# Optimization experiments

Measured on AMD Instinct MI355X. Metric: run time of the kernel, lower is better.

Reference implementation:

```python
import math
import jax, jax.numpy as jnp
from jax import lax

D_MODEL = 1024
BATCH = 8
SEQ = 2048
DEPTH = 4
DEC_BATCH = 16
DEC_SEQ = 32
PAST_LEN = 4096

CHUNK = 64
Q_BLOCK = 128
N_A_LAYERS = DEPTH // 2
N_B_LAYERS = DEPTH - N_A_LAYERS
MIX_IN = 3 * D_MODEL // 4
MEM_HEADS = 4
MEM_HEAD_DIM = 64
MEM_WIDTH = MEM_HEADS * MEM_HEAD_DIM
N_MEM = 256
SSM_GROUP = 16
SSM_GROUPS = MIX_IN // SSM_GROUP
SSM_STATE = 64
MLA_HEADS = 12
NOPE_DIM = 64
ROPE_DIM = 32
V_DIM = 64
KV_LORA = 256
Q_LORA = MIX_IN
ROPE_BASE = 10000.0
MLA_SCALE = (NOPE_DIM + ROPE_DIM) ** -0.5
MEM_SCALE = MEM_HEAD_DIM ** -0.5
D_FF = 2816
CONV_W = 3
EPS = 1e-6
NEG_INF = -1e30


def rms_norm(x, g):
    xf = x.astype(jnp.float32)
    y = xf * lax.rsqrt(jnp.mean(xf * xf, axis=-1, keepdims=True) + EPS)
    return (y * g.astype(jnp.float32)).astype(x.dtype)


def rope_angles(pos):
    inv_freq = 1.0 / (ROPE_BASE ** (jnp.arange(0, ROPE_DIM, 2, dtype=jnp.float32) / ROPE_DIM))
    ang = pos.astype(jnp.float32)[:, None] * inv_freq[None, :]
    return jnp.cos(ang), jnp.sin(ang)


def apply_rope(x, cos, sin):
    shape = (cos.shape[0],) + (1,) * (x.ndim - 3) + (cos.shape[1],)
    c, s = cos.reshape(shape), sin.reshape(shape)
    xf = x.astype(jnp.float32)
    half = ROPE_DIM // 2
    x1, x2 = xf[..., :half], xf[..., half:]
    return jnp.concatenate([x1 * c - x2 * s, x2 * c + x1 * s], axis=-1).astype(x.dtype)


def conv_ffn(x, ctx, w_in, conv_w, conv_b, w_out):
    u = x @ w_in
    L = u.shape[1]
    padded = jnp.concatenate([ctx.astype(u.dtype), u], axis=1)
    y = sum((padded[:, k:k + L] * conv_w[k] for k in range(CONV_W)), conv_b)
    a, g = jnp.split(y, 2, axis=-1)
    return (jax.nn.silu(g) * a) @ w_out, padded[:, L:]


def _complex_affine_combine(e1, e2):
    a1r, a1i, b1r, b1i = e1
    a2r, a2i, b2r, b2i = e2
    return (a2r * a1r - a2i * a1i, a2r * a1i + a2i * a1r,
            a2r * b1r - a2i * b1i + b2r, a2r * b1i + a2i * b1r + b2i)


def s5_mixer(u, h0_re, h0_im, a_re, a_im, log_dt, b_re, b_im, c_re, c_im, d_skip, w_glu, b_glu):
    f32 = jnp.float32
    Bsz, L, _ = u.shape
    a_re, a_im = a_re.astype(f32), a_im.astype(f32)
    dt = jnp.exp(log_dt.astype(f32))[:, None]
    mag = jnp.exp(a_re * dt)
    lam_re, lam_im = mag * jnp.cos(a_im * dt), mag * jnp.sin(a_im * dt)
    den = a_re * a_re + a_im * a_im
    x_re = lam_re - 1.0
    f_re = (x_re * a_re + lam_im * a_im) / den
    f_im = (lam_im * a_re - x_re * a_im) / den
    b_re, b_im = b_re.astype(f32), b_im.astype(f32)
    bb_re = f_re[..., None] * b_re - f_im[..., None] * b_im
    bb_im = f_re[..., None] * b_im + f_im[..., None] * b_re
    ug = u.astype(f32).reshape(Bsz, L, SSM_GROUPS, SSM_GROUP)
    bu_re = jnp.einsum('blgc,gnc->blgn', ug, bb_re)
    bu_im = jnp.einsum('blgc,gnc->blgn', ug, bb_im)
    if h0_re is not None:
        h0_re, h0_im = h0_re.astype(f32), h0_im.astype(f32)
        bu_re = bu_re.at[:, 0].add(lam_re * h0_re - lam_im * h0_im)
        bu_im = bu_im.at[:, 0].add(lam_re * h0_im + lam_im * h0_re)
    lam_re_t = jnp.broadcast_to(lam_re, (1, L) + lam_re.shape)
    lam_im_t = jnp.broadcast_to(lam_im, (1, L) + lam_im.shape)
    _, _, h_re, h_im = lax.associative_scan(
        _complex_affine_combine, (lam_re_t, lam_im_t, bu_re, bu_im), axis=1)
    y = (jnp.einsum('blgn,gcn->blgc', h_re, c_re.astype(f32))
         - jnp.einsum('blgn,gcn->blgc', h_im, c_im.astype(f32)))
    y = y.reshape(Bsz, L, MIX_IN) + d_skip.astype(f32) * u.astype(f32)
    y = jax.nn.gelu(y).astype(u.dtype)
    out = y * jax.nn.sigmoid(y @ w_glu + b_glu)
    return out, h_re[:, -1], h_im[:, -1]


def memory_kv(mem, mem_norm_g, w_mem_kv, mem_k_norm_g):
    Bsz, M, _ = mem.shape
    m = rms_norm(mem[None], mem_norm_g[:, None, None, :])
    kv = jnp.einsum('lbmd,ldk->lbmk', m, w_mem_kv)
    k, v = jnp.split(kv, 2, axis=-1)
    k = rms_norm(k.reshape(DEPTH, Bsz, M, MEM_HEADS, MEM_HEAD_DIM), mem_k_norm_g[:, None, None, None, :])
    return k, v.reshape(DEPTH, Bsz, M, MEM_HEADS, MEM_HEAD_DIM)


def memory_attend(q, k, v):
    s = jnp.einsum('bqhd,bkhd->bhqk', q, k, preferred_element_type=jnp.float32) * MEM_SCALE
    p = jax.nn.softmax(s, axis=-1).astype(v.dtype)
    return jnp.einsum('bhqk,bkhd->bqhd', p, v)


def mla_attend(q_nope, q_rope, k_nope, k_rope, v, q_chunk, k_chunk):
    s = (jnp.einsum('bqhd,bkhd->bhqk', q_nope, k_nope, preferred_element_type=jnp.float32)
         + jnp.einsum('bqhd,bkd->bhqk', q_rope, k_rope, preferred_element_type=jnp.float32)) * MLA_SCALE
    s = jnp.where(k_chunk[None, :] <= q_chunk[:, None], s, NEG_INF)
    p = jax.nn.softmax(s, axis=-1).astype(v.dtype)
    return jnp.einsum('bhqk,bkhd->bqhd', p, v)


def mla_attention(q_nope, q_rope, k_nope, k_rope, v, q_pos, k_pos):
    q_chunk, k_chunk = q_pos // CHUNK, k_pos // CHUNK
    Bsz, L = q_nope.shape[:2]
    if L % Q_BLOCK != 0:
        return mla_attend(q_nope, q_rope, k_nope, k_rope, v, q_chunk, k_chunk)
    nb = L // Q_BLOCK

    def to_blocks(t):
        return jnp.moveaxis(t.reshape((Bsz, nb, Q_BLOCK) + t.shape[2:]), 1, 0)

    def one_block(args):
        qn, qr, qc = args
        return mla_attend(qn, qr, k_nope, k_rope, v, qc, k_chunk)

    o = lax.map(one_block, (to_blocks(q_nope), to_blocks(q_rope), q_chunk.reshape(nb, Q_BLOCK)))
    return jnp.moveaxis(o, 0, 1).reshape(Bsz, L, MLA_HEADS, V_DIM)


def trunk(x, mem_k, mem_v, ssm_h0_re, ssm_h0_im, conv_ctx, past_latent, past_krope,
          norm_mix_g, w_mix_in, w_mix_out, norm_ffn_g, w_ffn_in, ffn_conv_w, ffn_conv_b, w_ffn_out,
          mem_q_norm_g,
          ssm_a_re, ssm_a_im, ssm_log_dt, ssm_b_re, ssm_b_im, ssm_c_re, ssm_c_im, ssm_d, w_glu, b_glu,
          kv_norm_g, w_dkv, latent_norm_g, krope_norm_g, w_uk, w_uv, k_nope_norm_g,
          q_latent_norm_g, w_uq, q_nope_norm_g, q_rope_norm_g):
    Bsz, L, _ = x.shape
    past = 0 if past_latent is None else past_latent.shape[1]
    q_pos = past + jnp.arange(L, dtype=jnp.int32)
    cos, sin = rope_angles(q_pos)
    if conv_ctx is None:
        conv_ctx = jnp.zeros((DEPTH, Bsz, CONV_W - 1, 2 * D_FF), x.dtype)
    h = x
    ssm_re_out, ssm_im_out, conv_out = [], [], []
    for layer in range(DEPTH):
        z = rms_norm(h, norm_mix_g[layer]) @ w_mix_in[layer]
        z_mix, z_mem = z[..., :MIX_IN], z[..., MIX_IN:]
        mq = rms_norm(z_mem.reshape(Bsz, L, MEM_HEADS, MEM_HEAD_DIM), mem_q_norm_g[layer])
        mem_out = memory_attend(mq, mem_k[layer], mem_v[layer]).reshape(Bsz, L, MEM_WIDTH)
        if layer < N_A_LAYERS:
            i = layer
            mix_out, hr, hi = s5_mixer(
                z_mix,
                None if ssm_h0_re is None else ssm_h0_re[i],
                None if ssm_h0_im is None else ssm_h0_im[i],
                ssm_a_re[i], ssm_a_im[i], ssm_log_dt[i], ssm_b_re[i], ssm_b_im[i],
                ssm_c_re[i], ssm_c_im[i], ssm_d[i], w_glu[i], b_glu[i])
            ssm_re_out.append(hr)
            ssm_im_out.append(hi)
        else:
            if layer == N_A_LAYERS:
                ckv = rms_norm(h, kv_norm_g) @ w_dkv
                new_latent = rms_norm(ckv[..., :KV_LORA], latent_norm_g)
                new_krope = apply_rope(rms_norm(ckv[..., KV_LORA:], krope_norm_g), cos, sin)
                if past_latent is None:
                    latent_all, krope_all = new_latent, new_krope
                else:
                    latent_all = jnp.concatenate([past_latent.astype(new_latent.dtype), new_latent], axis=1)
                    krope_all = jnp.concatenate([past_krope.astype(new_krope.dtype), new_krope], axis=1)
                Lk = latent_all.shape[1]
                k_pos = jnp.arange(Lk, dtype=jnp.int32)
                k_nope = rms_norm((latent_all @ w_uk).reshape(Bsz, Lk, MLA_HEADS, NOPE_DIM), k_nope_norm_g)
                v_all = (latent_all @ w_uv).reshape(Bsz, Lk, MLA_HEADS, V_DIM)
            j = layer - N_A_LAYERS
            q = (rms_norm(z_mix, q_latent_norm_g[j]) @ w_uq[j]).reshape(Bsz, L, MLA_HEADS, NOPE_DIM + ROPE_DIM)
            q_nope = rms_norm(q[..., :NOPE_DIM], q_nope_norm_g[j])
            q_rope = apply_rope(rms_norm(q[..., NOPE_DIM:], q_rope_norm_g[j]), cos, sin)
            mix_out = mla_attention(q_nope, q_rope, k_nope, krope_all, v_all, q_pos, k_pos).reshape(Bsz, L, MIX_IN)
        h = h + jnp.concatenate([mix_out, mem_out], axis=-1) @ w_mix_out[layer]
        f, ctx = conv_ffn(rms_norm(h, norm_ffn_g[layer]), conv_ctx[layer], w_ffn_in[layer],
                          ffn_conv_w[layer], ffn_conv_b[layer], w_ffn_out[layer])
        conv_out.append(ctx)
        h = h + f
    return h, new_latent, new_krope, jnp.stack(ssm_re_out), jnp.stack(ssm_im_out), jnp.stack(conv_out)


def setup_inputs(seed: int = 0) -> dict:
    key = jax.random.key(seed)
    ks = iter(jax.random.split(key, 64))
    f32 = jnp.float32

    def nrm(shape, scale=1.0):
        return scale * jax.random.normal(next(ks), shape, f32)

    def gain(shape):
        return 1.0 + nrm(shape, 0.05)

    D = D_MODEL
    inp = {}
    inp["x_prompt"] = nrm((BATCH, SEQ, D))
    inp["x_sample"] = nrm((DEC_BATCH, DEC_SEQ, D))
    inp["cache_mla_latent"] = nrm((DEC_BATCH, PAST_LEN, KV_LORA))
    inp["cache_mla_krope"] = nrm((DEC_BATCH, PAST_LEN, ROPE_DIM))
    inp["cache_mem_k"] = nrm((DEPTH, DEC_BATCH, N_MEM, MEM_HEADS, MEM_HEAD_DIM))
# ... rest of the reference not shown
```

## Files before the change

### kernel.hip

```cpp
#include <hip/hip_runtime.h>
#include <hip/hip_cooperative_groups.h>
#include <cstdio>
#include <cstdint>
namespace cg = cooperative_groups;

#define DI __device__ __forceinline__
#define LAS __attribute__((address_space(3)))
typedef unsigned short bf16_t;
typedef short bf16x8 __attribute__((ext_vector_type(8)));
typedef float f32x4 __attribute__((ext_vector_type(4)));
typedef float f32x2 __attribute__((ext_vector_type(2)));
typedef float f32x16 __attribute__((ext_vector_type(16)));
typedef unsigned u32x4 __attribute__((ext_vector_type(4)));
typedef unsigned u32x2 __attribute__((ext_vector_type(2)));
typedef __bf16 bfv2 __attribute__((ext_vector_type(2)));

constexpr int DM = 1024, SEQ = 2048, NB = 8, MP = NB * SEQ, DB = 16, DS = 32, MS = DB * DS, MT = MP + MS;
constexpr int PAST = 4096, LKS = PAST + DS;
constexpr int NLAT = MP + DB * LKS;
constexpr int SHALF = 8 * LKS;
constexpr int FF = 2816, FH = 1408;
constexpr int NMEM = 256;
constexpr float EPS = 1e-6f;
constexpr float LOG2E = 1.4426950408889634f;
// ... 514 lines not shown
}

struct AttnSrc {
    const bf16_t* kn; const bf16_t* kr; const bf16_t* vt; int ldv;
    const float* kf; const float* vf;
};
template <bool MLA>
DI void load_q(bf16x8 (&qf)[MLA ? 6 : 4], const bf16_t* qrow, const float* g_nope, const float* g_rope, float pos, float qscale, int hh) {
    float x[4][8]; float ss = 0.f;
#pragma unroll
    for (int s = 0; s < 4; ++s) { unpack8(*(const bf16x8*)(qrow + 16 * s + 8 * hh), x[s]);
#pragma unroll
        for (int j = 0; j < 8; ++j) ss += x[s][j] * x[s][j]; }
    ss += __shfl_xor(ss, 32);
    const float rn = __builtin_amdgcn_rsqf(ss * (1.f / 64.f) + EPS) * qscale;
#pragma unroll
    for (int s = 0; s < 4; ++s) { float o[8];
#pragma unroll
        for (int j = 0; j < 8; ++j) o[j] = x[s][j] * rn * g_nope[16 * s + 8 * hh + j];
        qf[s] = pack8(o); }
    if constexpr (MLA) {
        float x1[8], x2[8]; unpack8(*(const bf16x8*)(qrow + 64 + 8 * hh), x1); unpack8(*(const bf16x8*)(qrow + 80 + 8 * hh), x2);
        float s2 = 0.f;
#pragma unroll
        for (int j = 0; j < 8; ++j) s2 += x1[j] * x1[j] + x2[j] * x2[j];
        s2 += __shfl_xor(s2, 32);
        const float rr = __builtin_amdgcn_rsqf(s2 * (1.f / 32.f) + EPS);
        float o1[8], o2[8];
#pragma unroll
        for (int j = 0; j < 8; ++j) {
            const int i = 8 * hh + j;
            const float a1 = x1[j] * rr * g_rope[i], a2 = x2[j] * rr * g_rope[16 + i];
            const float invf = exp2f(-(float)i * 0.8304820237218406f);
            float sn, cs; sincos_ang(pos * invf, sn, cs);
            o1[j] = (a1 * cs - a2 * sn) * qscale; o2[j] = (a2 * cs + a1 * sn) * qscale;
        }
        qf[4] = pack8(o1); qf[5] = pack8(o2);
    }
}
template <bool MLA>
DI void attn_loadkv(const AttnSrc& S, int key0, bf16x8 (&kfr)[MLA ? 6 : 4], bf16x8 (&vfr)[2][2], int r, int hh) {
    if constexpr (MLA) {
#pragma unroll
        for (int s = 0; s < 4; ++s) kfr[s] = *(const bf16x8*)(S.kn + (size_t)(key0 + r) * 768 + 16 * s + 8 * hh);
#pragma unroll
        for (int s = 0; s < 2; ++s) kfr[4 + s] = *(const bf16x8*)(S.kr + (size_t)(key0 + r) * 32 + 16 * s + 8 * hh);
#pragma unroll
        for (int blk = 0; blk < 2; ++blk)
#pragma unroll
            for (int s = 0; s < 2; ++s) { const bf16_t* pv = S.vt + (size_t)(32 * blk + r) * S.ldv + key0 + 16 * s + 4 * hh;
                const u32x2 lo = *(const u32x2*)pv, hi = *(const u32x2*)(pv + 8); u32x4 w = {lo.x, lo.y, hi.x, hi.y}; vfr[blk][s] = __builtin_bit_cast(bf16x8, w); }
    } else {
#pragma unroll
        for (int s = 0; s < 4; ++s) { const float* pk = S.kf + (size_t)(key0 + r) * 256 + 16 * s + 8 * hh; const f32x4 a = *(const f32x4*)pk, b = *(const f32x4*)(pk + 4);
            float xx[8] = {a.x, a.y, a.z, a.w, b.x, b.y, b.z, b.w}; kfr[s] = pack8(xx); }
#pragma unroll
        for (int blk = 0; blk < 2; ++blk)
#pragma unroll
            for (int s = 0; s < 2; ++s) { float xx[8];
#pragma unroll
                for (int j = 0; j < 8; ++j) { const int key = key0 + 16 * s + 8 * (j >> 2) + 4 * hh + (j & 3); xx[j] = S.vf[(size_t)key * 256 + 32 * blk + r]; }
                vfr[blk][s] = pack8(xx); }
    }
}
template <bool MLA>
DI void attn_tiles(const bf16x8 (&qf)[MLA ? 6 : 4], const AttnSrc& S, int t0, int t1, float& m, float& l, f32x16 (&o)[2], int r, int hh) {
    constexpr int NS = MLA ? 6 : 4;
    bf16x8 kfr[NS], vfr[2][2];
    attn_loadkv<MLA>(S, t0 * 32, kfr, vfr, r, hh);
    for (int t = t0; t < t1; ++t) {
        bf16x8 kn_[NS], vn_[2][2];
        if constexpr (MLA) { const int tn = (t + 1 < t1) ? t + 1 : t; attn_loadkv<MLA>(S, tn * 32, kn_, vn_, r, hh); }
        f32x16 st;
#pragma unroll
        for (int i = 0; i < 16; ++i) st[i] = 0.f;
#pragma unroll
        for (int s = 0; s < NS; ++s) st = __builtin_amdgcn_mfma_f32_32x32x16_bf16(kfr[s], qf[s], st, 0, 0, 0);
        float mt = st[0];
#pragma unroll
        for (int i = 1; i < 16; ++i) mt = fmaxf(mt, st[i]);
        mt = fmaxf(mt, __shfl_xor(mt, 32));
        const float mn = fmaxf(m, mt), alpha = exp2f(m - mn);
        m = mn;
        float ps = 0.f; float p[16];
#pragma unroll
        for (int i = 0; i < 16; ++i) { p[i] = exp2f(st[i] - mn); ps += p[i]; }
        l = l * alpha + ps;
#pragma unroll
        for (int blk = 0; blk < 2; ++blk)
#pragma unroll
            for (int i = 0; i < 16; ++i) o[blk][i] *= alpha;
        bf16x8 pf[2]; pf[0] = pack8(p); pf[1] = pack8(p + 8);
#pragma unroll
        for (int blk = 0; blk < 2; ++blk)
#pragma unroll
            for (int s = 0; s < 2; ++s) o[blk] = __builtin_amdgcn_mfma_f32_32x32x16_bf16(vfr[blk][s], pf[s], o[blk], 0, 0, 0);
        if constexpr (MLA) {
#pragma unroll
            for (int s = 0; s < NS; ++s) kfr[s] = kn_[s];
#pragma unroll
            for (int blk = 0; blk < 2; ++blk)
#pragma unroll
                for (int s = 0; s < 2; ++s) vfr[blk][s] = vn_[blk][s];
        } else { if (t + 1 < t1) attn_loadkv<MLA>(S, (t + 1) * 32, kfr, vfr, r, hh); }
    }
}
DI void attn_store(const f32x16 (&o)[2], float l, bf16_t* orow  , int hh) {
    const float inv = 1.f / (l + __shfl_xor(l, 32));
#pragma unroll
    for (int blk = 0; blk < 2; ++blk)
#pragma unroll
        for (int i4 = 0; i4 < 4; ++i4) { u32x2 w; w.x = pk2(o[blk][4 * i4] * inv, o[blk][4 * i4 + 1] * inv); w.y = pk2(o[blk][4 * i4 + 2] * inv, o[blk][4 * i4 + 3] * inv);
            *(u32x2*)(orow + 32 * blk + 8 * i4 + 4 * hh) = w; }
}
DI void zero_o(f32x16 (&o)[2]) {
#pragma unroll
    for (int blk = 0; blk < 2; ++blk)
#pragma unroll
        for (int i = 0; i < 16; ++i) o[blk][i] = 0.f;
}

DI void mem_attn(const Frame& F, int l) {
    const int r = F.lane & 31, hh = F.lane >> 5; bf16_t* zb = WSB(WS_ZB);
    const int NPI = NB * 4 * 64, NSI = DB * 4;
    for (int it = F.gw; it < NPI + NSI; it += F.ngw) {
        int h, row0; const float *kp, *vp;
        if (it < NPI) { const int b = it >> 8, rem = it & 255; h = rem >> 6; row0 = b * SEQ + (rem & 63) * 32;
            kp = OUTP + O_MEMK + ((size_t)l * NB + b) * NMEM * 256; vp = OUTP + O_MEMV + ((size_t)l * NB + b) * NMEM * 256; }
        else { const int i2 = it - NPI, b = i2 >> 2; h = i2 & 3; row0 = MP + b * DS;
            kp = IN(4) + ((size_t)l * DB + b) * NMEM * 256; vp = IN(5) + ((size_t)l * DB + b) * NMEM * 256; }
        bf16_t* qrow = zb + (size_t)(row0 + r) * DM + 768 + h * 64;
        bf16x8 qf[4]; load_q<false>(qf, qrow, IN(20) + l * 64, nullptr, 0.f, 0.125f * LOG2E, hh);
        AttnSrc S; S.kn = nullptr; S.kr = nullptr; S.vt = nullptr; S.ldv = 0; S.kf = kp + h * 64; S.vf = vp + h * 64;
        float m = -INFINITY, lsum = 0.f; f32x16 o[2]; zero_o(o);
        attn_tiles<false>(qf, S, 0, NMEM / 32, m, lsum, o, r, hh);
        attn_store(o, lsum, qrow, hh);
    }
}
constexpr float MLA_QS = 0.10206207261596577f * LOG2E;
DI void mla_prompt(const Frame& F, int j) {
    const int r = F.lane & 31, hh = F.lane >> 5; bf16_t* zb = WSB(WS_ZB); const bf16_t* qb = WSB(WS_QB);
    const int NI = NB * 12 * 64;
    for (int k = 0;; ++k) {
        const int it = k * F.ngw + ((k & 1) ? (F.ngw - 1 - F.gw) : F.gw);
        if (k * F.ngw >= NI) break;
        if (it >= NI) continue;
        const int qblk = 63 - it / 96, rem = it % 96, b = rem / 12, h = rem % 12;
        const int row0 = b * SEQ + qblk * 32;
        bf16x8 qf[6]; load_q<true>(qf, qb + (size_t)(row0 + r) * 1280 + h * 96, IN(41) + j * 64, IN(42) + j * 32, (float)(qblk * 32 + r), MLA_QS, hh);
        AttnSrc S; S.kn = WSB(WS_KNP) + (size_t)b * SEQ * 768 + h * 64; S.kr = WSB(WS_KR) + (size_t)b * SEQ * 32;
        S.vt = WSB(WS_VTP) + (size_t)h * 64 * MP + (size_t)b * SEQ; S.ldv = MP; S.kf = nullptr; S.vf = nullptr;
        float m = -INFINITY, lsum = 0.f; f32x16 o[2]; zero_o(o);
        attn_tiles<true>(qf, S, 0, 2 * ((qblk >> 1) + 1), m, lsum, o, r, hh);
        attn_store(o, lsum, zb + (size_t)(row0 + r) * DM + h * 64, hh);
    }
}
DI void mla_sample(const Frame& F, int j, int half) {
    const int r = F.lane & 31, hh = F.lane >> 5; bf16_t* zb = WSB(WS_ZB); const bf16_t* qb = WSB(WS_QB);
    LAS float* Os = (LAS float*)F.lds; LAS float* Ms = (LAS float*)(F.lds + 65536); LAS float* Ls = (LAS float*)(F.lds + 65536 + 1024);
    for (int it = blockIdx.x; it < 96; it += gridDim.x) {
        const int bl = it / 12, h = it % 12, b = half * 8 + bl; const int row0 = MP + b * DS;
        bf16x8 qf[6]; load_q<true>(qf, qb + (size_t)(row0 + r) * 1280 + h * 96, IN(41) + j * 64, IN(42) + j * 32, (float)(PAST + r), MLA_QS, hh);
        AttnSrc S; S.kn = WSB(WS_KNS) + (size_t)bl * LKS * 768 + h * 64; S.kr = WSB(WS_KR) + ((size_t)MP + (size_t)b * LKS) * 32;
        S.vt = WSB(WS_VTS) + (size_t)h * 64 * SHALF + (size_t)bl * LKS; S.ldv = SHALF; S.kf = nullptr; S.vf = nullptr;
        float m = -INFINITY, lsum = 0.f; f32x16 o[2]; zero_o(o);
        const int t0 = F.wave * 17, t1 = (t0 + 17) < 129 ? (t0 + 17) : 129;
        attn_tiles<true>(qf, S, t0, t1, m, lsum, o, r, hh);
        const float lt = lsum + __shfl_xor(lsum, 32);
        if (hh == 0) { Ms[F.wave * 32 + r] = m; Ls[F.wave * 32 + r] = lt; }
#pragma unroll
        for (int blk = 0; blk < 2; ++blk)
#pragma unroll
            for (int i = 0; i < 16; ++i) { const int dv = 32 * blk + (i & 3) + 8 * (i >> 2) + 4 * hh; Os[(F.wave * 64 + dv) * 32 + r] = o[blk][i]; }
        __syncthreads();
        {
            const int q = F.tid & 31, dg = F.tid >> 5;
            float M = Ms[q];
#pragma unroll
            for (int w = 1; w < 8; ++w) M = fmaxf(M, Ms[w * 32 + q]);
            float L = 0.f, acc[4] = {0.f, 0.f, 0.f, 0.f};
#pragma unroll
            for (int w = 0; w < 8; ++w) { const float f = exp2f(Ms[w * 32 + q] - M); L += Ls[w * 32 + q] * f;
#pragma unroll
                for (int d = 0; d < 4; ++d) acc[d] += Os[(w * 64 + dg * 4 + d) * 32 + q] * f; }
            const float inv = 1.f / L;
            u32x2 w2; w2.x = pk2(acc[0] * inv, acc[1] * inv); w2.y = pk2(acc[2] * inv, acc[3] * inv);
            *(u32x2*)(zb + (size_t)(row0 + q) * DM + h * 64 + dg * 4) = w2;
        }
        __syncthreads();
    }
}

DI void latent_rows(const Frame& F) {
    const float* ckv = WSF(WS_CKV); bf16_t* lat = WSB(WS_LAT); bf16_t* kr = WSB(WS_KR);
    for (int row = F.gw; row < MT; row += F.ngw) {
        size_t drow; float* olat; float* okr; float pos;
        if (row < MP) { drow = row; olat = OUTP + O_LATP + (size_t)row * 256; okr = OUTP + O_KRP + (size_t)row * 32; pos = (float)(row & (SEQ - 1)); }
        else { const int rs = row - MP, b = rs >> 5, t = rs & 31; drow = (size_t)MP + (size_t)b * LKS + PAST + t; olat = OUTP + O_LATS + (size_t)rs * 256; okr = OUTP + O_KRS + (size_t)rs * 32; pos = (float)(PAST + t); }
        const f32x4 v = *(const f32x4*)(ckv + (size_t)row * 512 + F.lane * 4);
        const float ss = wave_sum((v.x * v.x + v.y * v.y) + (v.z * v.z + v.w * v.w));
        const float rn = __builtin_amdgcn_rsqf(ss * (1.f / 256.f) + EPS);
        const f32x4 o = v * rn * *(const f32x4*)(IN(34) + F.lane * 4);
        *(f32x4*)(olat + F.lane * 4) = o;
        u32x2 w; w.x = pk2(o.x, o.y); w.y = pk2(o.z, o.w); *(u32x2*)(lat + drow * 256 + F.lane * 4) = w;
        const float kv = F.lane < 32 ? ckv[(size_t)row * 512 + 256 + (F.lane & 31)] : 0.f;
        const float s2 = wave_sum(kv * kv);
        const float xn = kv * __builtin_amdgcn_rsqf(s2 * (1.f / 32.f) + EPS) * IN(35)[F.lane & 31];
        const float other = __shfl_xor(xn, 16);
        const int i = F.lane & 15; const float invf = exp2f(-(float)i * 0.8304820237218406f);
        float sn, cs; sincos_ang(pos * invf, sn, cs);
        const float ro = (F.lane & 16) ? (xn * cs + other * sn) : (xn * cs - other * sn);
        if (F.lane < 32) { okr[F.lane] = ro; kr[drow * 32 + F.lane] = (bf16_t)(pk2(ro, 0.f) & 0xffffu); }
    }
}

DI void conv_ffn(const Frame& F, int l, int half) {
    const bf16_t* ub = WSB(WS_UB); bf16_t* act = WSB(WS_ACT);
    const float* cw = IN(15) + (size_t)l * 3 * 2 * FF; const float* cb = IN(16) + (size_t)l * 2 * FF;
    const int NG = FH / 8;
    const int total = MT * NG;
    for (int idx = blockIdx.x * 512 + F.tid; idx < total; idx += gridDim.x * 512) {
        const int row = idx / NG, c = (idx - row * NG) * 8;
        int t, L, b; const bool smp = row >= MP;
        if (!smp) { b = row >> 11; t = row & (SEQ - 1); L = SEQ; } else { const int rs = row - MP; b = rs >> 5; t = rs & 31; L = DS; }
        const int ca = half * FH + c, cgt = FF + half * FH + c;
        float ya[8], yg[8];
        { const f32x4 b0 = *(const f32x4*)(cb + ca), b1 = *(const f32x4*)(cb + ca + 4), g0 = *(const f32x4*)(cb + cgt), g1 = *(const f32x4*)(cb + cgt + 4);
          ya[0] = b0.x; ya[1] = b0.y; ya[2] = b0.z; ya[3] = b0.w; ya[4] = b1.x; ya[5] = b1.y; ya[6] = b1.z; ya[7] = b1.w;
          yg[0] = g0.x; yg[1] = g0.y; yg[2] = g0.z; yg[3] = g0.w; yg[4] = g1.x; yg[5] = g1.y; yg[6] = g1.z; yg[7] = g1.w; }
        float ua2[8], ug2[8];
#pragma unroll
        for (int k = 0; k < 3; ++k) {
            const int tt = t - 2 + k;
            float xa[8], xg[8];
            if (tt >= 0) { unpack8(*(const bf16x8*)(ub + (size_t)(row - 2 + k) * FF + c), xa); unpack8(*(const bf16x8*)(ub + (size_t)(row - 2 + k) * FF + FH + c), xg); }
            else if (smp) { const float* cx = IN(8) + (((size_t)l * DB + b) * 2 + (tt + 2)) * 2 * FF;
                const f32x4 a0 = *(const f32x4*)(cx + ca), a1 = *(const f32x4*)(cx + ca + 4), g0 = *(const f32x4*)(cx + cgt), g1 = *(const f32x4*)(cx + cgt + 4);
                xa[0] = a0.x; xa[1] = a0.y; xa[2] = a0.z; xa[3] = a0.w; xa[4] = a1.x; xa[5] = a1.y; xa[6] = a1.z; xa[7] = a1.w;
                xg[0] = g0.x; xg[1] = g0.y; xg[2] = g0.z; xg[3] = g0.w; xg[4] = g1.x; xg[5] = g1.y; xg[6] = g1.z; xg[7] = g1.w; }
            else {
#pragma unroll
                for (int q = 0; q < 8; ++q) { xa[q] = 0.f; xg[q] = 0.f; } }
            const f32x4 wa0 = *(const f32x4*)(cw + (size_t)k * 2 * FF + ca), wa1 = *(const f32x4*)(cw + (size_t)k * 2 * FF + ca + 4);
            const f32x4 wg0 = *(const f32x4*)(cw + (size_t)k * 2 * FF + cgt), wg1 = *(const f32x4*)(cw + (size_t)k * 2 * FF + cgt + 4);
            const float wa[8] = {wa0.x, wa0.y, wa0.z, wa0.w, wa1.x, wa1.y, wa1.z, wa1.w}, wg[8] = {wg0.x, wg0.y, wg0.z, wg0.w, wg1.x, wg1.y, wg1.z, wg1.w};
#pragma unroll
            for (int q = 0; q < 8; ++q) { ya[q] += wa[q] * xa[q]; yg[q] += wg[q] * xg[q]; if (k == 2) { ua2[q] = xa[q]; ug2[q] = xg[q]; } }
        }
        float o[8];
#pragma unroll
        for (int q = 0; q < 8; ++q) o[q] = ya[q] * yg[q] / (1.f + __expf(-yg[q]));
        *(bf16x8*)(act + (size_t)row * FH + c) = pack8(o);
        if (t >= L - 2) {
            float* cs = OUTP + (smp ? O_CONVS : O_CONVP) + (((size_t)l * (smp ? DB : NB) + b) * 2 + (t - (L - 2))) * 2 * FF;
            *(f32x4*)(cs + ca) = (f32x4){ua2[0], ua2[1], ua2[2], ua2[3]}; *(f32x4*)(cs + ca + 4) = (f32x4){ua2[4], ua2[5], ua2[6], ua2[7]};
            *(f32x4*)(cs + cgt) = (f32x4){ug2[0], ug2[1], ug2[2], ug2[3]}; *(f32x4*)(cs + cgt + 4) = (f32x4){ug2[4], ug2[5], ug2[6], ug2[7]};
        }
    }
}

DI void epi_clear(pg8::Epi& e) { e.mode = 0; e.rs = nullptr; e.rs_n = 0; e.rs_inv = 0.f; e.ob = nullptr; e.ldob = 0; e.of = nullptr; e.ldof = 0; e.part = nullptr; e.yb = nullptr; e.bias = nullptr; e.gain = nullptr; e.fin = 0; }
DI bool get_gemm(const Frame& F, int l, int st, int slot, pg8::Gemm& g, pg8::Epi& e) {
    epi_clear(e);
    const int s = l & 1; const bool A = l < 2;
    const int mo = A ? 4 : 6;
    if (st == 0) {
        if (slot == 0) { g = {WSB(WS_HB), WSB(WS_WMIXIN + s * 2 * MiB), MT, DM, DM, DM, DM};
            e.rs = WSF(WS_PARTH); e.rs_n = 16; e.rs_inv = 1.f / DM; e.ob = WSB(WS_ZB); e.ldob = DM; e.part = WSF(WS_PARTZ); return true; }
        if (slot == 1 && l == 0) { g = {WSB(WS_MEMB), WSB(WS_WMEMKV), NB * NMEM, 2048, DM, DM, DM};
            e.rs = WSF(WS_RSMEM); e.rs_n = 1; e.of = WSF(WS_KVRAW); e.ldof = 2048; return true; }
        if (slot == 1 && l == 2) { g = {WSB(WS_HB), WSB(WS_WDKV), MT, 512, DM, DM, DM};
            e.rs = WSF(WS_PARTH); e.rs_n = 16; e.rs_inv = 1.f / DM; e.of = WSF(WS_CKV); e.ldof = 512; return true; }
        return false;
    }
    if (A && st == 3) { if (slot) return false; g = {WSB(WS_QB), WSB(WS_WGU + s * 2 * MiB), MT, 768, 768, 768, 768};
        e.mode = 2; e.yb = WSB(WS_QB); e.bias = IN(31) + l * 768; e.ob = WSB(WS_ZB); e.ldob = DM; return true; }
    if (!A && st == 1) { if (slot) return false; g = {WSB(WS_ZB), WSB(WS_WGU + s * 2 * MiB), MT, 1280, 768, DM, 768};
        e.rs = WSF(WS_PARTZ); e.rs_n = 12; e.rs_inv = 1.f / 768.f; e.ob = WSB(WS_QB); e.ldob = 1280; return true; }
    if (!A && (st == 2 || st == 4)) {
        const int ns = st == 2 ? 4 : 2; if (slot >= ns) return false;
        const int which = st == 2 ? slot : slot + 2;
        const bf16_t* latp = WSB(WS_LAT); const bf16_t* lats = WSB(WS_LAT) + ((size_t)MP + (st == 4 ? (size_t)SHALF : 0)) * 256;
        if (which == 0) { g = {latp, WSB(WS_WUK), MP, 768, 256, 256, 256}; e.mode = 3; e.gain = IN(38); e.ob = WSB(WS_KNP); e.ldob = 768; }
        else if (which == 1) { g = {WSB(WS_WUV), latp, 768, MP, 256, 256, 256}; e.ob = WSB(WS_VTP); e.ldob = MP; }
        else if (which == 2) { g = {lats, WSB(WS_WUK), SHALF, 768, 256, 256, 256}; e.mode = 3; e.gain = IN(38); e.ob = WSB(WS_KNS); e.ldob = 768; }
        else { g = {WSB(WS_WUV), lats, 768, SHALF, 256, 256, 256}; e.ob = WSB(WS_VTS); e.ldob = SHALF; }
        return true;
    }
    if (st == mo) { if (slot) return false; g = {WSB(WS_ZB), WSB(WS_WMIXOUT + s * 2 * MiB), MT, DM, DM, DM, DM};
        e.mode = 1; e.of = OUTP + O_Y; e.ldof = DM; e.fin = 1; e.ob = WSB(WS_HB); e.ldob = DM; e.part = WSF(WS_PARTH); return true; }
    if (st == mo + 1) { if (slot) return false; g = {WSB(WS_HB), WSB(WS_WFFNIN), MT, FF, DM, DM, DM};
        e.rs = WSF(WS_PARTH); e.rs_n = 16; e.rs_inv = 1.f / DM; e.ob = WSB(WS_UB); e.ldob = FF; return true; }
    if (st == mo + 3) {
        if (slot == 0) { g = {WSB(WS_ACT), WSB(WS_WFFNOUT), MT, DM, FH, FH, FF}; e.mode = 1; e.of = OUTP + O_Y; e.ldof = DM; e.fin = 0; return true; }
        if (slot == 1) { g = {WSB(WS_HB), WSB(WS_WFFNIN) + (size_t)FF * DM, MT, FF, DM, DM, DM};
            e.rs = WSF(WS_PARTH); e.rs_n = 16; e.rs_inv = 1.f / DM; e.ob = WSB(WS_UB); e.ldob = FF; return true; }
        return false;
    }
    if (st == mo + 5) { if (slot) return false; g = {WSB(WS_ACT), WSB(WS_WFFNOUT) + FH, MT, DM, FH, FH, FF};
        e.mode = 1; e.of = OUTP + O_Y; e.ldof = DM; e.fin = 1; e.ob = WSB(WS_HB); e.ldob = DM; e.part = WSF(WS_PARTH); return true; }
    return false;
}

constexpr int NPHASE = 1 + 10 + 10 + 12 + 12;

__global__ void __launch_bounds__(NWAVES * 64, 2) yoco_fwd(Params prm) {
    extern __shared__ __attribute__((aligned(16))) unsigned char lds_raw[];
    cg::grid_group grid = cg::this_grid();
    for (int pi = prm.lo; pi < prm.hi; ++pi) {
        Frame F; F.lds = (LAS unsigned char*)lds_raw; { int t_ = threadIdx.x; asm volatile("" : "+v"(t_)); F.tid = t_; } F.lane = F.tid & 63; F.wave = __builtin_amdgcn_readfirstlane(F.tid >> 6);
        F.gw = blockIdx.x * NWAVES + F.wave; F.ngw = gridDim.x * NWAVES;
        if (pi == 0) {
            conv_small_weights(F, 0); conv_ffnin(F, 0); conv_ffnout(F, 0);
            conv_weight(F, IN(33), 288, DM, 288, IN(32), WSB(WS_WDKV), 0);
            conv_weight(F, IN(36), 768, 256, 768, nullptr, WSB(WS_WUK), 1);
            conv_weight(F, IN(37), 768, 256, 768, nullptr, WSB(WS_WUV), 0);
            for (int ll = 0; ll < 4; ++ll) conv_weight(F, IN(19) + (size_t)ll * DM * 512, 512, DM, 512, IN(18) + ll * DM, WSB(WS_WMEMKV) + (size_t)ll * 512 * DM, 0);
            rows_x(F); rows_mem(F); rows_cache(F);
        } else {
            int l, st;
            if (pi <= 20) { l = (pi - 1) / 10; st = (pi - 1) - l * 10; } else { l = 2 + (pi - 21) / 12; st = (pi - 21) - (l - 2) * 12; }
            const bool A = l < 2;
            if (A) {
                if (st == 1) { if (l == 0) kv_finalize(F); else conv_ffnout(F, l); s5_pass<1>(F, l); }
                else if (st == 2) { s5_pass<2>(F, l); mem_attn(F, l); }
                else if (st == 6) { conv_ffn(F, l, 0); conv_small_weights(F, l + 1); }
                else if (st == 8) { conv_ffn(F, l, 1); conv_ffnin(F, l + 1); }
            } else {
                if (st == 1) { conv_ffnout(F, l); if (l == 2) latent_rows(F); mem_attn(F, l); }
                else if (st == 3) mla_sample(F, l - 2, 0);
                else if (st == 5) mla_sample(F, l - 2, 1);
                else if (st == 8) { conv_ffn(F, l, 0); if (l < 3) conv_small_weights(F, l + 1); }
                else if (st == 10) { conv_ffn(F, l, 1); if (l < 3) conv_ffnin(F, l + 1); }
            }
            __syncthreads();
            int done_units = 0;
            for (int slot = 0; slot < 4; ++slot) {
                pg8::Gemm g; pg8::Epi e;
                if (!get_gemm(F, l, st, slot, g, e)) break;
                pg8::StaticOrder S; const int G = gridDim.x;
                S.init(g.M, g.N, G, (int)((blockIdx.x + G - (done_units % G)) % G));
                { int t_ = F.tid; asm volatile("" : "+v"(t_)); pg8::gemm_phase(F.lds, g, S, e, t_); }
                done_units += S.nwg;
            }
            if (!A && st == 4) { __syncthreads(); { int t_ = F.tid; asm volatile("" : "+v"(t_)); F.tid = t_; F.lane = t_ & 63; } mla_prompt(F, l - 2); }
        }
        if (pi + 1 < prm.hi) grid.sync();
    }
}

extern "C" void kernel_launch(void* const* d_in, const int* in_sizes, int n_in, void* d_out, int out_size, void* d_ws, size_t ws_size, hipStream_t stream) {
    static int grid = 0;
    if (grid == 0) {
        if (n_in != 43 || (size_t)out_size != O_END || ws_size < WS_END) {
            fprintf(stderr, "kernel_launch: unexpected shapes: n_in %d out %d (want %zu) ws %zu (need %zu)\n", n_in, out_size, (size_t)O_END, ws_size, (size_t)WS_END); grid = -1; return; }
        int dev = 0, cus = 0, per_cu = 0;
        hipGetDevice(&dev); hipDeviceGetAttribute(&cus, hipDeviceAttributeMultiprocessorCount, dev);
        hipFuncSetAttribute((const void*)yoco_fwd, hipFuncAttributeMaxDynamicSharedMemorySize, LDS_BYTES);
        hipOccupancyMaxActiveBlocksPerMultiprocessor(&per_cu, (const void*)yoco_fwd, NWAVES * 64, LDS_BYTES);
        if (per_cu < 1) { fprintf(stderr, "kernel_launch: occupancy query gives %d\n", per_cu); per_cu = 1; }
        grid = cus * per_cu;
        (void)hipGetLastError();
    }
    if (grid < 0) return;
    Params p{};
    for (int i = 0; i < 43; ++i) p.in[i] = (const float*)d_in[i];
    p.out = (float*)d_out; p.ws = (unsigned char*)d_ws; p.lo = 0; p.hi = NPHASE;
    void* args[] = {&p};
    hipError_t e = hipLaunchCooperativeKernel((const void*)yoco_fwd, dim3(grid), dim3(NWAVES * 64), args, LDS_BYTES, stream);
    if (e != hipSuccess) fprintf(stderr, "cooperative launch failed: %s (grid %d)\n", hipGetErrorString(e), grid);
}
```

Before: 6.301 ms.

## Replace cooperative grid sync with hierarchical per-XCD atomic barrier

Replaces cg grid.sync between the ~45 phases with a two-level barrier: blocks first gather per XCD (identified via the hardware XCC_ID register), then one leader per XCD joins a top-level counter. This is meant to cut the cost of each grid-wide barrier by keeping most atomic traffic local to an XCD. It adds a hipMemsetAsync of a workspace control region every launch, spin timeouts, and a risk of overlapping WS_BAR with other workspace data or of memory-ordering bugs.

New measurement: 5.300 ms. 15.9% less time.

```diff
diff --git a/kernel.hip b/kernel.hip
--- a/kernel.hip
+++ b/kernel.hip
@@ -840,11 +840,80 @@
     return false;
 }
 
+
+#define XB_TMO      128
+#define XB_XCNT(j)  (256  + 64 * (j))
+#define XB_XSUB(j)  (1280 + 64 * (j))
+#define XB_XGEN(j)  (2304 + 64 * (j))
+#define XB_TOP      3328
+#define XB_TOPGEN   3392
+#define XCD_BAR_WORDS 3456
+#define XB_SPIN_CAP (1u << 22)
+DI unsigned xb_ld(unsigned* p)              { return __hip_atomic_load(p, __ATOMIC_RELAXED, __HIP_MEMORY_SCOPE_AGENT); }
+DI unsigned xb_add(unsigned* p, unsigned v) { return __hip_atomic_fetch_add(p, v, __ATOMIC_RELAXED, __HIP_MEMORY_SCOPE_AGENT); }
+DI unsigned xb_xcc_id() { return (unsigned)__builtin_amdgcn_s_getreg((3 << 11) | 20) & 0xFu; }
+#define XB_SPIN(cond, bar) do { unsigned _sp = 0; while (cond) { __builtin_amdgcn_s_sleep(1); \
+    if ((++_sp & 255u) == 0u) { if (xb_ld(&(bar)[XB_TMO])) break; if (_sp > XB_SPIN_CAP) { atomicAdd(&(bar)[XB_TMO], 1u); break; } } } } while (0)
+struct XcdBarrier { unsigned* bar; unsigned x; volatile LAS unsigned* st; };
+DI XcdBarrier xcd_barrier_post(unsigned* bar, volatile LAS unsigned* st) {
+    XcdBarrier b; b.bar = bar; b.x = xb_xcc_id(); b.st = st;
+    if (threadIdx.x == 0) (void)xb_add(&bar[XB_XCNT(b.x)], 1u);
+    return b;
+}
+DI void xcd_barrier_complete(unsigned* bar, unsigned x, unsigned& nloc, unsigned& nx) {
+    const unsigned G = gridDim.x * gridDim.y * gridDim.z;
+    unsigned sum, cnt, mine, sp = 0u;
+    for (;;) {
+        sum = 0u; cnt = 0u; mine = 0u;
+#pragma unroll
+        for (unsigned j = 0; j < 16; ++j) { const unsigned c = xb_ld(&bar[XB_XCNT(j)]); sum += c; cnt += (c > 0u) ? 1u : 0u; mine = (j == x) ? c : mine; }
+        if (sum == G) break;
+        __builtin_amdgcn_s_sleep(1);
+        if ((++sp & 255u) == 0u) { if (xb_ld(&bar[XB_TMO])) break; if (sp > XB_SPIN_CAP) { atomicAdd(&bar[XB_TMO], 1u); break; } }
+    }
+    nloc = mine > 0u ? mine : 1u; nx = cnt > 0u ? cnt : 1u;
+}
+DI void xcd_barrier(const XcdBarrier& b) {
+    asm volatile("s_waitcnt vmcnt(0)" ::: "memory");
+    __syncthreads();
+    if (threadIdx.x == 0) {
+        unsigned* bar = b.bar;
+        __builtin_amdgcn_s_waitcnt(0);
+        unsigned nloc = b.st[0], nx = b.st[1];
+        if (nloc == 0u) { xcd_barrier_complete(bar, b.x, nloc, nx); b.st[0] = nloc; b.st[1] = nx; }
+        const unsigned old = xb_add(&bar[XB_XSUB(b.x)], 1u);
+        const unsigned gen = old / nloc;
+        if (old + 1u == (gen + 1u) * nloc) {
+            __builtin_amdgcn_fence(__ATOMIC_RELEASE, "agent");
+            asm volatile("s_waitcnt vmcnt(0)" ::: "memory");
+            const unsigned og = xb_add(&bar[XB_TOP], 1u);
+            const unsigned tg = og / nx;
+            if (og + 1u == (tg + 1u) * nx) xb_add(&bar[XB_TOPGEN], 1u);
+            else XB_SPIN(xb_ld(&bar[XB_TOPGEN]) == tg, bar);
+            __builtin_amdgcn_fence(__ATOMIC_ACQUIRE, "agent");
+            xb_add(&bar[XB_XGEN(b.x)], 1u);
+            asm volatile("s_waitcnt vmcnt(0)" ::: "memory");
+        } else {
+            XB_SPIN(xb_ld(&bar[XB_XGEN(b.x)]) == gen, bar);
+            __builtin_amdgcn_fence(__ATOMIC_ACQUIRE, "agent");
+            asm volatile("s_waitcnt vmcnt(0)" ::: "memory");
+        }
+    }
+    __syncthreads();
+}
+constexpr int MISC_OFF = 131072 + 320;
+constexpr size_t WS_BAR = 16384;
+constexpr size_t CTL_ZERO_BYTES = 65536;
+
 constexpr int NPHASE = 1 + 10 + 10 + 12 + 12;
 
 __global__ void __launch_bounds__(NWAVES * 64, 2) yoco_fwd(Params prm) {
     extern __shared__ __attribute__((aligned(16))) unsigned char lds_raw[];
     cg::grid_group grid = cg::this_grid();
+    volatile LAS unsigned* misc = (volatile LAS unsigned*)((LAS unsigned char*)lds_raw + MISC_OFF);
+    if (threadIdx.x < 32) misc[threadIdx.x] = 0u;
+    __syncthreads();
+    const XcdBarrier xbar = xcd_barrier_post((unsigned*)(prm.ws + WS_BAR), misc + 8);
     for (int pi = prm.lo; pi < prm.hi; ++pi) {
         Frame F; F.lds = (LAS unsigned char*)lds_raw; { int t_ = threadIdx.x; asm volatile("" : "+v"(t_)); F.tid = t_; } F.lane = F.tid & 63; F.wave = __builtin_amdgcn_readfirstlane(F.tid >> 6);
         F.gw = blockIdx.x * NWAVES + F.wave; F.ngw = gridDim.x * NWAVES;
@@ -883,7 +952,7 @@
             }
             if (!A && st == 4) { __syncthreads(); { int t_ = F.tid; asm volatile("" : "+v"(t_)); F.tid = t_; F.lane = t_ & 63; } mla_prompt(F, l - 2); }
         }
-        if (pi + 1 < prm.hi) grid.sync();
+        if (pi + 1 < prm.hi) { if (pi == prm.lo) grid.sync(); else xcd_barrier(xbar); }
     }
 }
 
@@ -901,6 +970,7 @@
         (void)hipGetLastError();
     }
     if (grid < 0) return;
+    if (hipMemsetAsync(d_ws, 0, CTL_ZERO_BYTES, stream) != hipSuccess) { fprintf(stderr, "memset failed\n"); return; }
     Params p{};
     for (int i = 0; i < 43; ++i) p.in[i] = (const float*)d_in[i];
     p.out = (float*)d_out; p.ws = (unsigned char*)d_ws; p.lo = 0; p.hi = NPHASE;
```
